# Kernel tuning notes

Hardware: AMD Instinct MI355X
Metric: run time of the kernel (lower is better)

Reference implementation:

```python
"""Hybrid decoder trunk: DEPTH post-norm (DeepNorm) layers with parallel head groups.

Each layer:
  mod = SiLU(c) @ W_mod + b_mod -> (shift, scale, gate) for the mixer and for the FFN
  h   = x * (1 + scale1) + shift1                          (adaLN modulation)
  p   = h @ W_in                                           (one combined input projection)
  head group A (512 ch, 8 channel groups): short gated conv  B * conv3(C * u)
  head group B (512 ch, 8 heads of 64):    RWKV-7 time mixing (data-dependent decay,
                                           vector in-context learning rate, delta-rule state)
  mix = concat(A, B) @ W_out                               (one output projection)
  x   = LayerNorm(alpha * x + (1 + gate1) * mix)
  h   = x * (1 + scale2) + shift2
  x   = LayerNorm(alpha * x + (1 + gate2) * SwiGLU(h))

Inputs: x (BATCH, SEQ, D_MODEL), c (BATCH, D_MODEL), per-layer parameters stacked on a
leading DEPTH axis. Output: (BATCH, SEQ, D_MODEL).
"""
import jax, jax.numpy as jnp
from jax import lax

D_MODEL = 1024
BATCH = 4
SEQ = 8192
DEPTH = 4

CONV_WIDTH = D_MODEL // 2
CONV_K = 3
RWKV_WIDTH = D_MODEL - CONV_WIDTH
HEAD_SIZE = 64
RWKV_HEADS = RWKV_WIDTH // HEAD_SIZE
D_DECAY_LORA = 64
D_AAA_LORA = 64
D_GATE_LORA = 128
D_FF = -(-8 * D_MODEL // (3 * 256)) * 256
N_MOD = 6
DEEPNORM_ALPHA = (2.0 * DEPTH) ** 0.25
DEEPNORM_BETA = (8.0 * DEPTH) ** -0.25
LN_EPS = 1e-5
GN_EPS = 64e-5

N_CONV_COLS = 3 * CONV_WIDTH
N_SHIFT_COLS = 3 * RWKV_WIDTH + D_DECAY_LORA + D_AAA_LORA + D_GATE_LORA
N_IN_COLS = N_CONV_COLS + N_SHIFT_COLS


def layer_norm(x, g, b):
    xf = x.astype(jnp.float32)
    mu = jnp.mean(xf, axis=-1, keepdims=True)
    var = jnp.mean(jnp.square(xf - mu), axis=-1, keepdims=True)
    y = (xf - mu) * lax.rsqrt(var + LN_EPS)
    return (y * g.astype(jnp.float32) + b.astype(jnp.float32)).astype(x.dtype)


def token_shift(p):
    return jnp.pad(p, ((0, 0), (1, 0), (0, 0)))[:, :-1, :]


def heads(t):
    return t.reshape(t.shape[:-1] + (RWKV_HEADS, HEAD_SIZE))


def short_conv_mixer(p_conv, conv_w):
    b_gate, c_gate, u = jnp.split(p_conv, 3, axis=-1)
    z = c_gate * u
    zc = lax.conv_general_dilated(
        z, conv_w.astype(z.dtype)[:, None, :], window_strides=(1,),
        padding=[(CONV_K - 1, 0)],
        dimension_numbers=('NWC', 'WIO', 'NWC'),
        feature_group_count=CONV_WIDTH)
    return b_gate * zc


def rwkv7_scan(r, decay, k, v, a_vec, b_vec):
    def step(state, inp):
        r_t, w_t, k_t, v_t, a_t, b_t = inp
        sa = jnp.einsum('bhvk,bhk->bhv', state, a_t)
        state = (state * w_t[:, :, None, :]
                 + sa[..., None] * b_t[:, :, None, :]
                 + v_t[..., None] * k_t[:, :, None, :])
        y_t = jnp.einsum('bhvk,bhk->bhv', state, r_t)
        return state, y_t
    xs = tuple(jnp.moveaxis(t, 1, 0) for t in (r, decay, k, v, a_vec, b_vec))
    bsz = r.shape[0]
    s0 = jnp.zeros((bsz, RWKV_HEADS, HEAD_SIZE, HEAD_SIZE), jnp.float32)
    _, ys = lax.scan(step, s0, xs)
    return jnp.moveaxis(ys, 0, 1)


def rwkv7_mixer(p_shift, mu_shift, w0, w_decay_up, a0, a_up, g_up, k_k, k_a, r_k, lnx_g, lnx_b):
    p = p_shift + mu_shift * (token_shift(p_shift) - p_shift)
    i1 = RWKV_WIDTH
    i2 = 2 * RWKV_WIDTH
    i3 = 3 * RWKV_WIDTH
    i4 = i3 + D_DECAY_LORA
    i5 = i4 + D_AAA_LORA
    r, k, v, w_lo, a_lo, g_lo = jnp.split(p, [i1, i2, i3, i4, i5], axis=-1)
    w_log = -jax.nn.softplus(-(w0 + jnp.tanh(w_lo) @ w_decay_up)) - 0.5
    decay = jnp.exp(-jnp.exp(w_log.astype(jnp.float32)))
    a = jax.nn.sigmoid(a0 + a_lo @ a_up)
    g = jax.nn.sigmoid(g_lo) @ g_up
    kk = heads((k * k_k).astype(jnp.float32))
    kk = kk * lax.rsqrt(jnp.maximum(jnp.sum(jnp.square(kk), -1, keepdims=True), 1e-24))
    k = k * (1.0 + (a - 1.0) * k_a)
    rh = heads(r).astype(jnp.float32)
    kh = heads(k).astype(jnp.float32)
    vh = heads(v).astype(jnp.float32)
    ah = heads(a).astype(jnp.float32)
    y = rwkv7_scan(rh, heads(decay), kh, vh, -kk, kk * ah)
    mu = jnp.mean(y, -1, keepdims=True)
    var = jnp.mean(jnp.square(y - mu), -1, keepdims=True)
    yn = (y - mu) * lax.rsqrt(var + GN_EPS)
    yn = yn.reshape(y.shape[:-2] + (RWKV_WIDTH,)) * lnx_g + lnx_b
    bonus = jnp.sum(rh * kh * r_k.astype(jnp.float32), -1, keepdims=True) * vh
    out = yn + bonus.reshape(y.shape[:-2] + (RWKV_WIDTH,))
    return (out * g).astype(p_shift.dtype)


def setup_inputs(seed: int = 0) -> dict:
    key = jax.random.key(seed)
    ks = jax.random.split(key, 24)

    def nrm(k, shape, scale):
        return jax.random.normal(k, shape, jnp.float32) * scale

    L, D = DEPTH, D_MODEL
    return {
        "x": nrm(ks[0], (BATCH, SEQ, D), 1.0),
        "c": nrm(ks[1], (BATCH, D), 1.0),
        "w_mod": nrm(ks[2], (L, D, N_MOD * D), 0.1 * D ** -0.5),
        "b_mod": nrm(ks[3], (L, N_MOD * D), 0.02),
        "w_in": nrm(ks[4], (L, D, N_IN_COLS), D ** -0.5),
        "conv_w": nrm(ks[5], (L, CONV_K, CONV_WIDTH), CONV_K ** -0.5),
        "mu_shift": jax.random.uniform(ks[6], (L, N_SHIFT_COLS), jnp.float32),
        "w0": jax.random.uniform(ks[7], (L, RWKV_WIDTH), jnp.float32, -5.0, -1.0),
        "w_decay_up": nrm(ks[8], (L, D_DECAY_LORA, RWKV_WIDTH), 0.1 * D_DECAY_LORA ** -0.5),
        "a0": nrm(ks[9], (L, RWKV_WIDTH), 0.1),
        "a_up": nrm(ks[10], (L, D_AAA_LORA, RWKV_WIDTH), 0.1 * D_AAA_LORA ** -0.5),
        "g_up": nrm(ks[11], (L, D_GATE_LORA, RWKV_WIDTH), D_GATE_LORA ** -0.5),
        "k_k": 0.85 + nrm(ks[12], (L, RWKV_WIDTH), 0.02),
        "k_a": 1.0 + nrm(ks[13], (L, RWKV_WIDTH), 0.02),
        "r_k": nrm(ks[14], (L, RWKV_HEADS, HEAD_SIZE), 0.1),
        "lnx_g": 1.0 + nrm(ks[15], (L, RWKV_WIDTH), 0.02),
        "lnx_b": nrm(ks[16], (L, RWKV_WIDTH), 0.02),
        "w_out": nrm(ks[17], (L, D, D), DEEPNORM_BETA * D ** -0.5),
        "ln1_g": 1.0 + nrm(ks[18], (L, D), 0.02),
        "ln1_b": nrm(ks[19], (L, D), 0.02),
        "w_ffn_in": nrm(ks[20], (L, D, 2 * D_FF), D ** -0.5),
        "w_ffn_out": nrm(ks[21], (L, D_FF, D), DEEPNORM_BETA * D_FF ** -0.5),
        "ln2_g": 1.0 + nrm(ks[22], (L, D), 0.02),
        "ln2_b": nrm(ks[23], (L, D), 0.02),
    }


def reference(x, c, w_mod, b_mod, w_in, conv_w, mu_shift, w0, w_decay_up, a0, a_up, g_up,
              k_k, k_a, r_k, lnx_g, lnx_b, w_out, ln1_g, ln1_b, w_ffn_in, w_ffn_out,
              ln2_g, ln2_b):
    silu_c = jax.nn.silu(c)
    for l in range(DEPTH):
        mod = silu_c @ w_mod[l] + b_mod[l]
        sh1, sc1, gt1, sh2, sc2, gt2 = [m[:, None, :] for m in jnp.split(mod, N_MOD, axis=-1)]

        h = x * (1.0 + sc1) + sh1
        p = h @ w_in[l]
        y_conv = short_conv_mixer(p[..., :N_CONV_COLS], conv_w[l])
        y_rwkv = rwkv7_mixer(p[..., N_CONV_COLS:], mu_shift[l], w0[l], w_decay_up[l], a0[l],
                             a_up[l], g_up[l], k_k[l], k_a[l], r_k[l], lnx_g[l], lnx_b[l])
        mix = jnp.concatenate([y_conv, y_rwkv], axis=-1) @ w_out[l]
        x = layer_norm(DEEPNORM_ALPHA * x + (1.0 + gt1) * mix, ln1_g[l], ln1_b[l])

        h = x * (1.0 + sc2) + sh2
        gate, up = jnp.split(h @ w_ffn_in[l], 2, axis=-1)
        f = (jax.nn.silu(gate) * up) @ w_ffn_out[l]
        x = layer_norm(DEEPNORM_ALPHA * x + (1.0 + gt2) * f, ln2_g[l], ln2_b[l])
    return x
```

## Files before the change

kernel.hip:

```cpp
#include <hip/hip_runtime.h>
#include <hip/hip_cooperative_groups.h>
#include <cstdio>
#include <cstdint>
namespace cg = cooperative_groups;
namespace pg8 {
#define PG8_LAS __attribute__((address_space(3)))
typedef unsigned short bf16_t;
typedef short bf16x8 __attribute__((ext_vector_type(8)));
typedef float f32x4 __attribute__((ext_vector_type(4)));
typedef unsigned u32x4 __attribute__((ext_vector_type(4)));
constexpr int BM = 256, BK = 64, HALF = 128, HTB = HALF * BK * 2  , STAGE_BYTES = 8 * HTB, NXCD = 8, WGM = 8;

__host__ __device__ __forceinline__ int lds_byte(int r, int c) { const int st = (r >> 4) * 2 + (c >> 5), rr = r & 15, cc = c & 31, ob = rr * 64 + cc * 2; return st * 1024 + (ob ^ (((ob >> 9) & 1) << 5)); }
__host__ __device__ __forceinline__ void stage_rc(int b, int& R, int& C) { const int st = b / 1024, sb = b % 1024, swz = sb ^ (((sb >> 9) & 1) << 5); R = (st >> 1) * 16 + swz / 64; C = (st & 1) * 32 + (swz % 64) / 2; }
__host__ __device__ __forceinline__ int perm32(int rho) { const int n = rho >> 4, i = rho & 15; return 8 * (i >> 2) + 4 * n + (i & 3); }

struct Unit { int pm, pn; };
struct Gemm { const bf16_t* A; const bf16_t* Bt; int M, N, K; };

struct StaticOrder {
    int nM, nN, nwg, G, c;
    __host__ __device__ void init(int M, int N, int G_, int c_) { nM = M / BM; nN = N / BM; nwg = nM * nN; G = G_; c = c_; }
    __host__ __device__ bool next(int i, Unit& u) const {
        const long L = (long)i * G + c; if (L >= nwg) return false;
// ... 9 lines not shown
struct EpiBf16 {
    static constexpr bool PERM = true, AFTER_DRAIN = false;
    bf16_t* O; int ldc;
    __device__ __forceinline__ void operator()(const f32x4 (&acc)[2][2][4][2], const Unit& u, int wr, int wc, int fr, int fq) const {
        const int row0 = u.pm * BM + wr * 64 + fr; const int col0 = u.pn * BM + wc * 32 + 8 * fq;
#pragma unroll
        for (int ai = 0; ai < 2; ++ai)
#pragma unroll
            for (int m = 0; m < 4; ++m) { bf16_t* rowp = O + (size_t)(row0 + ai * HALF + m * 16) * ldc + col0;
#pragma unroll
                for (int bj = 0; bj < 2; ++bj) { const f32x4 v0 = acc[ai][bj][m][0], v1 = acc[ai][bj][m][1];
                    u32x4 w; w.x = cvt_pk_bf16(v0[0], v0[1]); w.y = cvt_pk_bf16(v0[2], v0[3]); w.z = cvt_pk_bf16(v1[0], v1[1]); w.w = cvt_pk_bf16(v1[2], v1[3]);
                    *(u32x4*)(rowp + bj * HALF) = w; } }
    }
};
struct EpiRes {
    static constexpr bool PERM = true, AFTER_DRAIN = false;
    const float* xsrc; float* zdst; const float* gt; float alpha; const float* stats; const float* lng; const float* lnb;
    __device__ __forceinline__ void operator()(const f32x4 (&acc)[2][2][4][2], const Unit& u, int wr, int wc, int fr, int fq) const {
        typedef float f32x2e __attribute__((ext_vector_type(2)));
        const int row0 = u.pm * BM + wr * 64 + fr; const int col0 = u.pn * BM + wc * 32 + 8 * fq;
        const float* gtb = gt + (size_t)(u.pm >> 5) * 6144 + col0;
        const bool ln = stats != nullptr;
#pragma unroll
        for (int bj = 0; bj < 2; ++bj)
#pragma unroll
            for (int n = 0; n < 2; ++n) {
                const int co = bj * HALF + 4 * n;
                const f32x4 g = *(const f32x4*)(gtb + co) + 1.0f;
                f32x4 lg = {1.f, 1.f, 1.f, 1.f}, lb = {0.f, 0.f, 0.f, 0.f};
                if (ln) { lg = *(const f32x4*)(lng + col0 + co); lb = *(const f32x4*)(lnb + col0 + co); }
#pragma unroll
                for (int ai = 0; ai < 2; ++ai)
#pragma unroll
                    for (int m = 0; m < 4; ++m) { const int r = row0 + ai * HALF + m * 16; const size_t o = (size_t)r * 1024 + col0 + co;
                        f32x4 xv = *(const f32x4*)(xsrc + o);
                        if (ln) { const f32x2e st = *(const f32x2e*)(stats + 2 * (size_t)r); xv = (xv - st.x) * st.y * lg + lb; }
                        *(f32x4*)(zdst + o) = xv * alpha + g * acc[ai][bj][m][n]; }
            }
    }
};
struct EpiSwiGLU {
    static constexpr bool PERM = true, AFTER_DRAIN = false;
    bf16_t* O; int ldc;
    __device__ __forceinline__ void operator()(const f32x4 (&acc)[2][2][4][2], const Unit& u, int wr, int wc, int fr, int fq) const {
        const int row0 = u.pm * BM + wr * 64 + fr; const int col0 = u.pn * HALF + wc * 32 + 8 * fq;
#pragma unroll
        for (int ai = 0; ai < 2; ++ai)
#pragma unroll
            for (int m = 0; m < 4; ++m) { bf16_t* rowp = O + (size_t)(row0 + ai * HALF + m * 16) * ldc + col0;
                float r[8];
#pragma unroll
                for (int n = 0; n < 2; ++n)
#pragma unroll
// ... 119 lines not shown
#undef PG8_LDA
#undef PG8_LDB
#undef PG8_MMA
#undef PG8_WAIT_V
#undef PG8_WAIT_L
#undef PG8_BAR
#undef PG8_SCHED
}
}
constexpr int BATCH = 4, SEQ = 8192, D = 1024, DEPTH = 4, M = BATCH * SEQ;
constexpr int HS = 64, NH = 8, DFF = 2816, NIN = 3328, SHIFT0 = 1536, NLK = 256, NLN = 1536, NMOD = 6144;
constexpr float ALPHA = 1.681792830507429f;
constexpr float LN_EPS = 1e-5f, GN_EPS = 64e-5f;
constexpr int NWAVES = 8, NTHR = 512, LDS_BYTES = 147456;
constexpr size_t MiB = 1u << 20;
constexpr size_t WS_STATS = 1 * MiB + 512 * 1024;
constexpr size_t WS_MOD = 1 * MiB;
constexpr size_t WS_W = 2 * MiB, W_LAYER = 25 * MiB + 768 * 1024;
constexpr size_t WO_IN = 0, WO_LORA = 6 * MiB + 512 * 1024, WO_OUT = WO_LORA + 768 * 1024, WO_FI = WO_OUT + 2 * MiB, WO_FO = WO_FI + 11 * MiB;
constexpr size_t WS_H = 106 * MiB;
constexpr size_t WS_LORA = 106 * MiB;
constexpr size_t WS_MIX = 202 * MiB;
constexpr size_t WS_P = 266 * MiB;
constexpr size_t WS_ACT = 474 * MiB;
constexpr size_t WS_END = 490 * MiB;
static_assert(WO_FO + (size_t)D * DFF * 2 == W_LAYER && WS_W + DEPTH * W_LAYER <= WS_H && WS_LORA + (size_t)M * NLN * 2 <= WS_MIX && WS_P + (size_t)M * NIN * 2 <= WS_ACT, "ws map");

typedef unsigned short bf16;
typedef float f32x4 __attribute__((ext_vector_type(4)));
typedef unsigned u32x4 __attribute__((ext_vector_type(4)));
typedef unsigned u32x2 __attribute__((ext_vector_type(2)));
#define LAS __attribute__((address_space(3)))
__device__ __forceinline__ unsigned f2bf(float f) { unsigned u = __builtin_bit_cast(unsigned, f); return (u + 0x7fffu + ((u >> 16) & 1u)) >> 16; }
__device__ __forceinline__ unsigned pk2(float lo, float hi) { return f2bf(lo) | (f2bf(hi) << 16); }
__device__ __forceinline__ float bf2f(unsigned short v) { return __builtin_bit_cast(float, (unsigned)v << 16); }
__device__ __forceinline__ float bflo(unsigned w) { return __builtin_bit_cast(float, w << 16); }
__device__ __forceinline__ float bfhi(unsigned w) { return __builtin_bit_cast(float, w & 0xffff0000u); }
__device__ __forceinline__ float sigmoidf_(float x) { return __builtin_amdgcn_rcpf(1.0f + __expf(-x)); }
__device__ __forceinline__ float wave_sum(float v) {
#pragma unroll
    for (int o = 1; o < 64; o <<= 1) v += __shfl_xor(v, o);
// ... 62 lines not shown
        const int l = item / 96, jc = item % 96;
        const float* wp = KIN(I_WMOD) + ((size_t)l * D + wave * 128) * NMOD + jc * 64 + lane;
        float a0 = 0.f, a1 = 0.f, a2 = 0.f, a3 = 0.f;
#pragma unroll 8
        for (int i = 0; i < 128; ++i) { const float w = wp[(size_t)i * NMOD]; const int ii = wave * 128 + i;
            a0 += sc[ii] * w; a1 += sc[1024 + ii] * w; a2 += sc[2048 + ii] * w; a3 += sc[3072 + ii] * w; }
        red[(wave * 4 + 0) * 64 + lane] = a0; red[(wave * 4 + 1) * 64 + lane] = a1; red[(wave * 4 + 2) * 64 + lane] = a2; red[(wave * 4 + 3) * 64 + lane] = a3;
        __syncthreads();
        if (tid < 256) { const int bb = tid >> 6, ln = tid & 63; float s = 0.f;
#pragma unroll
            for (int w = 0; w < 8; ++w) s += red[(w * 4 + bb) * 64 + ln];
            MOD[(size_t)(l * BATCH + bb) * NMOD + jc * 64 + ln] = s + KIN(I_BMOD)[(size_t)l * NMOD + jc * 64 + ln]; }
        __syncthreads();
    }
}
template <bool LN, bool WRITE_H, bool WRITE_X> __device__ __forceinline__ void row_pass(const float* xin, float* xout, float* stats, bf16* H, const float* lg, const float* lb, const float* modsh, const float* modsc, int gw, int NGW, int lane) {
    for (int m = gw; m < M; m += NGW) {
        const f32x4* xr = (const f32x4*)(xin + (size_t)m * D) + lane;
        f32x4 v[4];
#pragma unroll
        for (int j = 0; j < 4; ++j) v[j] = xr[64 * j];
        if (LN) {
            float s = 0.f;
#pragma unroll
            for (int j = 0; j < 4; ++j) s += (v[j].x + v[j].y) + (v[j].z + v[j].w);
            const float mean = wave_sum(s) * (1.f / D); float s2 = 0.f;
#pragma unroll
            for (int j = 0; j < 4; ++j) { v[j] = v[j] - mean; s2 += (v[j].x * v[j].x + v[j].y * v[j].y) + (v[j].z * v[j].z + v[j].w * v[j].w); }
            const float rstd = 1.f / sqrtf(wave_sum(s2) * (1.f / D) + LN_EPS);
            f32x4* xo = (f32x4*)(xout + (size_t)m * D) + lane;
            if (!WRITE_X && lane == 0) { stats[2 * (size_t)m] = mean; stats[2 * (size_t)m + 1] = rstd; }
#pragma unroll
            for (int j = 0; j < 4; ++j) { const f32x4 g = ((const f32x4*)lg)[lane + 64 * j], bb = ((const f32x4*)lb)[lane + 64 * j]; v[j] = v[j] * rstd * g + bb; if (WRITE_X) xo[64 * j] = v[j]; }
        }
        if (WRITE_H) {
            const int b = m / SEQ;
            const f32x4* sh = (const f32x4*)(modsh + (size_t)b * NMOD) + lane; const f32x4* sc = (const f32x4*)(modsc + (size_t)b * NMOD) + lane;
            u32x2* ho = (u32x2*)(H + (size_t)m * D) + lane;
#pragma unroll
            for (int j = 0; j < 4; ++j) { const f32x4 h = v[j] * (sc[64 * j] + 1.0f) + sh[64 * j]; u32x2 o; o.x = pk2(h.x, h.y); o.y = pk2(h.z, h.w); ho[64 * j] = o; }
        }
    }
}
__device__ __forceinline__ void p2a_conv_act(const bf16* P, bf16* MIX, bf16* ACT, const float* convw, const float* mu, int gw, int NGW, int lane) {
    float cw[3][8];
#pragma unroll
    for (int k = 0; k < 3; ++k)
#pragma unroll
        for (int i = 0; i < 8; ++i) cw[k][i] = convw[k * 512 + lane * 8 + i];
    float mul[4];
#pragma unroll
    for (int i = 0; i < 4; ++i) mul[i] = mu[1536 + lane * 4 + i];
    for (int run = gw; run < M / 16; run += NGW) {
        const int m0 = run * 16, t0 = m0 % SEQ;
        float z1[8], z2[8], pl[4];
#pragma unroll
        for (int i = 0; i < 8; ++i) { z1[i] = 0.f; z2[i] = 0.f; }
#pragma unroll
        for (int i = 0; i < 4; ++i) pl[i] = 0.f;
        if (t0 > 0) {
            const bf16* p1 = P + (size_t)(m0 - 1) * NIN; const bf16* p2 = P + (size_t)(m0 - 2) * NIN;
            const u32x4 c1 = *(const u32x4*)(p1 + 512 + lane * 8), u1 = *(const u32x4*)(p1 + 1024 + lane * 8);
            const u32x4 c2 = *(const u32x4*)(p2 + 512 + lane * 8), u2 = *(const u32x4*)(p2 + 1024 + lane * 8);
#pragma unroll
            for (int q = 0; q < 4; ++q) { z1[2 * q] = bflo(c1[q]) * bflo(u1[q]); z1[2 * q + 1] = bfhi(c1[q]) * bfhi(u1[q]); z2[2 * q] = bflo(c2[q]) * bflo(u2[q]); z2[2 * q + 1] = bfhi(c2[q]) * bfhi(u2[q]); }
            const u32x2 l1 = *(const u32x2*)(p1 + 3072 + lane * 4);
            pl[0] = bflo(l1.x); pl[1] = bfhi(l1.x); pl[2] = bflo(l1.y); pl[3] = bfhi(l1.y);
        }
        for (int tt = 0; tt < 16; ++tt) {
            const bf16* p0 = P + (size_t)(m0 + tt) * NIN;
            const u32x4 bb = *(const u32x4*)(p0 + lane * 8), cc = *(const u32x4*)(p0 + 512 + lane * 8), uu = *(const u32x4*)(p0 + 1024 + lane * 8);
            const u32x2 ll = *(const u32x2*)(p0 + 3072 + lane * 4);
            float z0[8], bg[8], y[8];
#pragma unroll
            for (int q = 0; q < 4; ++q) { z0[2 * q] = bflo(cc[q]) * bflo(uu[q]); z0[2 * q + 1] = bfhi(cc[q]) * bfhi(uu[q]); bg[2 * q] = bflo(bb[q]); bg[2 * q + 1] = bfhi(bb[q]); }
#pragma unroll
            for (int i = 0; i < 8; ++i) { y[i] = bg[i] * (cw[0][i] * z2[i] + cw[1][i] * z1[i] + cw[2][i] * z0[i]); z2[i] = z1[i]; z1[i] = z0[i]; }
            u32x4 o; o.x = pk2(y[0], y[1]); o.y = pk2(y[2], y[3]); o.z = pk2(y[4], y[5]); o.w = pk2(y[6], y[7]);
            *(u32x4*)(MIX + (size_t)(m0 + tt) * D + lane * 8) = o;
            float cur[4] = {bflo(ll.x), bfhi(ll.x), bflo(ll.y), bfhi(ll.y)}, av[4];
#pragma unroll
            for (int i = 0; i < 4; ++i) { const float xs = cur[i] + mul[i] * (pl[i] - cur[i]); pl[i] = cur[i];
                av[i] = (lane < 16) ? tanhf(xs) : ((lane < 32) ? xs : sigmoidf_(xs)); }
            u32x2 oa; oa.x = pk2(av[0], av[1]); oa.y = pk2(av[2], av[3]);
            *(u32x2*)(ACT + (size_t)(m0 + tt) * NLK + lane * 4) = oa;
        }
    }
}
template <int CTRL, int RMASK> __device__ __forceinline__ float dpp_m(float v) { return __builtin_bit_cast(float, __builtin_amdgcn_update_dpp(0, __builtin_bit_cast(int, v), CTRL, RMASK, 0xf, true)); }
__device__ __forceinline__ float wave_total(float v) {
    v += dpp_m<0x111, 0xf>(v); v += dpp_m<0x112, 0xf>(v); v += dpp_m<0x114, 0xf>(v); v += dpp_m<0x118, 0xf>(v);
    v += dpp_m<0x142, 0xa>(v);
    v += dpp_m<0x143, 0xc>(v);
    return __builtin_bit_cast(float, __builtin_amdgcn_readlane(__builtin_bit_cast(int, v), 63));
}
typedef short s4v __attribute__((ext_vector_type(4)));
typedef float f32x2_t __attribute__((ext_vector_type(2)));
typedef __bf16 bf16x2_t __attribute__((ext_vector_type(2)));
typedef LAS unsigned short LB;
__device__ __forceinline__ unsigned cvtpk(float lo, float hi) { f32x2_t v = {lo, hi}; bf16x2_t b = __builtin_convertvector(v, bf16x2_t); return __builtin_bit_cast(unsigned, b); }
constexpr int LDT = 24, LDJ = 72;
constexpr int SZ_J = 16 * LDJ * 2, SZ_C = 64 * LDT * 2, SZ_S = 16 * LDT * 2;
constexpr int SL_AT = 0, SL_QE = SL_AT + SZ_J, SL_BPT = SL_QE + SZ_J, SL_KET = SL_BPT + SZ_C, SL_VT = SL_KET + SZ_C, SL_WV = SL_VT + SZ_C, SL_PC = SL_WV + SZ_S, SL_BON = SL_PC + 256, SLOT_BYTES = SL_BON + 64;
constexpr int SC_BT = 0, SC_KT = SC_BT + SZ_J, SC_RT = SC_KT + SZ_J, SC_ATT = SC_RT + SZ_J, SC_BTT = SC_ATT + SZ_C, SC_NP = SC_BTT + SZ_C, SC_NPT = SC_NP + SZ_S, SC_TM = SC_NPT + SZ_S, SC_TT = SC_TM + SZ_S,
              SC_NAKT = SC_TT + SZ_S, SC_MRB = SC_NAKT + SZ_S, SC_X = SC_MRB + SZ_S, SCR_BYTES = SC_X + SZ_S;
constexpr int CK_SLOTS = 0, CK_SCR = 4 * SLOT_BYTES, CK_YBUF = CK_SCR + 4 * SCR_BYTES, CK_END = CK_YBUF + 64 * 64 * 2;
static_assert(SLOT_BYTES % 16 == 0 && SCR_BYTES % 16 == 0 && CK_END <= LDS_BYTES, "chunked-scan LDS map");
__device__ __forceinline__ f32x4 mm16(const LB* A, int lda, const LB* BT, int ldb, f32x4 acc, int c, int q) {
    const s4v a = *(const LAS s4v*)(A + c * lda + 4 * q);
    const s4v b = *(const LAS s4v*)(BT + c * ldb + 4 * q);
    return __builtin_amdgcn_mfma_f32_16x16x16bf16_1k(a, b, acc, 0, 0, 0);
}
__device__ __forceinline__ f32x4 mm64(const LB* A, const LB* BT, int c, int q) {
    f32x4 acc = {0.f, 0.f, 0.f, 0.f};
#pragma unroll
// ... 265 lines not shown

constexpr int XB_ST_OFF = LDS_BYTES - 64;
static_assert(CK_END <= XB_ST_OFF && pg8::STAGE_BYTES <= XB_ST_OFF, "barrier LDS words clear of the phase scratch");
__global__ void __launch_bounds__(NTHR, 2) fwd_megakernel(Args a) {
    extern __shared__ __attribute__((aligned(16))) unsigned char lds_g[];
    cg::grid_group grid = cg::this_grid();
#define PHASE_IDS() int tid = threadIdx.x; asm volatile("" : "+v"(tid)); const int lane = tid & 63, wave = __builtin_amdgcn_readfirstlane(tid >> 6); const int G = gridDim.x, gw = blockIdx.x * NWAVES + wave, NGW = G * NWAVES; (void)lane; (void)gw; (void)NGW; (void)G
#define WSP(T, off) ((T*)(KWS() + (off)))
#define LDS_P ((PG8_LAS unsigned char*)lds_g)
    if (threadIdx.x == 0) { ((volatile LAS unsigned*)((LAS unsigned char*)lds_g + XB_ST_OFF))[0] = 0u; ((volatile LAS unsigned*)((LAS unsigned char*)lds_g + XB_ST_OFF))[1] = 0u; }
    __syncthreads();
    (void)xcd_barrier_post((unsigned*)KWS(), (volatile LAS unsigned*)((LAS unsigned char*)lds_g + XB_ST_OFF));
#define GSYNC() do { XcdBarrier b_; b_.bar = (unsigned*)KWS(); b_.x = xb_xcc_id(); b_.st = (volatile LAS unsigned*)((LAS unsigned char*)lds_g + XB_ST_OFF); xcd_barrier(b_); } while (0)
    { PHASE_IDS(); p0_mod(a, lds_g, tid, wave, lane); p0_weights(a, lds_g, gw, NGW, wave, lane); }
    grid.sync();
    { PHASE_IDS(); const float* MOD = WSP(const float, WS_MOD); row_pass<false, true, false>(KIN(I_X), nullptr, nullptr, WSP(bf16, WS_H), nullptr, nullptr, MOD + 0, MOD + 1024, gw, NGW, lane); }
    GSYNC();

    for (int l = 0; l < DEPTH; ++l) {
        { pg8::Gemm g{WSP(const bf16, WS_H), WSP(const bf16, WS_W + (size_t)l * W_LAYER + WO_IN), M, NIN, D}; pg8::StaticOrder S; S.init(M, NIN, (int)gridDim.x, (int)blockIdx.x); pg8::EpiBf16 E{WSP(bf16, WS_P), NIN};
          pg8::gemm_phase<pg8::EpiBf16, pg8::StaticOrder, true, true>(LDS_P, g, S, E); }
        GSYNC();
        { PHASE_IDS(); p2a_conv_act(WSP(const bf16, WS_P), WSP(bf16, WS_MIX), WSP(bf16, WS_ACT), KIN(I_CONVW) + (size_t)l * 3 * 512, KIN(I_MU) + (size_t)l * 1792, gw, NGW, lane); }
        GSYNC();
        { pg8::Gemm g{WSP(const bf16, WS_ACT), WSP(const bf16, WS_W + (size_t)l * W_LAYER + WO_LORA), M, NLN, NLK}; pg8::StaticOrder S; S.init(M, NLN, (int)gridDim.x, (int)blockIdx.x); pg8::EpiBf16 E{WSP(bf16, WS_LORA), NLN};
          pg8::gemm_phase<pg8::EpiBf16, pg8::StaticOrder, true, true>(LDS_P, g, S, E); }
        GSYNC();
        { PHASE_IDS(); p3_chunked<1>(l, lds_g, WSP(const bf16, WS_P), WSP(const bf16, WS_LORA), WSP(bf16, WS_MIX), WSP(float, WS_ACT), tid, wave, lane); }
        GSYNC();
        { PHASE_IDS(); p3_chunked<2>(l, lds_g, WSP(const bf16, WS_P), WSP(const bf16, WS_LORA), WSP(bf16, WS_MIX), WSP(float, WS_ACT), tid, wave, lane); }
        GSYNC();
        { pg8::Gemm g{WSP(const bf16, WS_MIX), WSP(const bf16, WS_W + (size_t)l * W_LAYER + WO_OUT), M, D, D}; pg8::StaticOrder S; S.init(M, D, (int)gridDim.x, (int)blockIdx.x);
          pg8::EpiRes E{l == 0 ? KIN(I_X) : (const float*)KOUT(), KOUT(), WSP(const float, WS_MOD) + (size_t)l * BATCH * NMOD + 2048, ALPHA,
                        l == 0 ? (const float*)nullptr : WSP(const float, WS_STATS), KIN(I_LN2G) + (size_t)(l > 0 ? l - 1 : 0) * D, KIN(I_LN2B) + (size_t)(l > 0 ? l - 1 : 0) * D};
          pg8::gemm_phase<pg8::EpiRes, pg8::StaticOrder, true, true>(LDS_P, g, S, E); }
        GSYNC();
        { PHASE_IDS(); const float* modl = WSP(const float, WS_MOD) + (size_t)l * BATCH * NMOD;
          row_pass<true, true, false>(KOUT(), KOUT(), WSP(float, WS_STATS), WSP(bf16, WS_H), KIN(I_LN1G) + (size_t)l * D, KIN(I_LN1B) + (size_t)l * D, modl + 3072, modl + 4096, gw, NGW, lane); }
        GSYNC();
        { pg8::Gemm g{WSP(const bf16, WS_H), WSP(const bf16, WS_W + (size_t)l * W_LAYER + WO_FI), M, 2 * DFF, D}; pg8::StaticOrder S; S.init(M, 2 * DFF, (int)gridDim.x, (int)blockIdx.x); pg8::EpiSwiGLU E{WSP(bf16, WS_P), DFF};
          pg8::gemm_phase<pg8::EpiSwiGLU, pg8::StaticOrder, true, true>(LDS_P, g, S, E); }
        GSYNC();
        { pg8::Gemm g{WSP(const bf16, WS_P), WSP(const bf16, WS_W + (size_t)l * W_LAYER + WO_FO), M, D, DFF}; pg8::StaticOrder S; S.init(M, D, (int)gridDim.x, (int)blockIdx.x);
          pg8::EpiRes E{(const float*)KOUT(), KOUT(), WSP(const float, WS_MOD) + (size_t)l * BATCH * NMOD + 5120, ALPHA, WSP(const float, WS_STATS), KIN(I_LN1G) + (size_t)l * D, KIN(I_LN1B) + (size_t)l * D};
          pg8::gemm_phase<pg8::EpiRes, pg8::StaticOrder, true, true>(LDS_P, g, S, E); }
        GSYNC();
        { PHASE_IDS();
          if (l + 1 < DEPTH) { const float* modn = WSP(const float, WS_MOD) + (size_t)(l + 1) * BATCH * NMOD;
              row_pass<true, true, false>(KOUT(), KOUT(), WSP(float, WS_STATS), WSP(bf16, WS_H), KIN(I_LN2G) + (size_t)l * D, KIN(I_LN2B) + (size_t)l * D, modn + 0, modn + 1024, gw, NGW, lane); }
          else row_pass<true, false, true>(KOUT(), KOUT(), nullptr, nullptr, KIN(I_LN2G) + (size_t)l * D, KIN(I_LN2B) + (size_t)l * D, nullptr, nullptr, gw, NGW, lane); }
        if (l + 1 < DEPTH) GSYNC();
    }
}

extern "C" void kernel_launch(void* const* d_in, const int* in_sizes, int n_in, void* d_out, int out_size, void* d_ws, size_t ws_size, hipStream_t stream) {
    static int grid = 0;
    if (grid == 0) {
        if (n_in != 24 || out_size != M * D || ws_size < WS_END) { fprintf(stderr, "kernel_launch: unexpected problem (n_in %d out %d ws %zu)\n", n_in, out_size, ws_size); grid = -1; return; }
        int dev = 0, cus = 0, per_cu = 0;
        hipGetDevice(&dev); hipDeviceGetAttribute(&cus, hipDeviceAttributeMultiprocessorCount, dev);
        if (hipFuncSetAttribute((const void*)fwd_megakernel, hipFuncAttributeMaxDynamicSharedMemorySize, LDS_BYTES) != hipSuccess) { fprintf(stderr, "kernel_launch: hipFuncSetAttribute failed\n"); grid = -1; return; }
        if (hipOccupancyMaxActiveBlocksPerMultiprocessor(&per_cu, (const void*)fwd_megakernel, NTHR, LDS_BYTES) != hipSuccess || per_cu < 1) { fprintf(stderr, "kernel_launch: occupancy query says %d\n", per_cu); per_cu = 1; }
        (void)hipGetLastError();
        grid = cus;
        fprintf(stderr, "kernel_launch: grid %d (cus %d, per_cu %d)\n", grid, cus, per_cu);
// ... 11 lines not shown
```

Baseline: 5.728 ms.

## Store residual stream in fp16 and write normalized x back instead of deferred LN stats

The fp32 residual stream and its deferred per-row LayerNorm statistics are replaced by an fp16 residual buffer. Row passes now write the normalized x directly, and the residual GEMM epilogues read and write fp16 without reapplying LN. The mixer output buffer is moved into the output tensor's memory, and software prefetching of the next row is added to the row pass and conv kernels. This roughly halves residual-stream traffic at the cost of fp16 rounding of the residual state across layers, which risks accuracy loss or overflow.

```diff
diff --git a/kernel.hip b/kernel.hip
--- a/kernel.hip
+++ b/kernel.hip
@@ -3,6 +3,10 @@
 #include <cstdio>
 #include <cstdint>
 namespace cg = cooperative_groups;
+typedef _Float16 hf2_t __attribute__((ext_vector_type(2)));
+typedef float ff2_t __attribute__((ext_vector_type(2)));
+__device__ __forceinline__ unsigned pkh2(float lo, float hi) { ff2_t v = {lo, hi}; hf2_t h = __builtin_convertvector(v, hf2_t); return __builtin_bit_cast(unsigned, h); }
+__device__ __forceinline__ ff2_t uph2(unsigned w) { hf2_t h = __builtin_bit_cast(hf2_t, w); return __builtin_convertvector(h, ff2_t); }
 namespace pg8 {
 #define PG8_LAS __attribute__((address_space(3)))
 typedef unsigned short bf16_t;
@@ -47,30 +51,30 @@
                     *(u32x4*)(rowp + bj * HALF) = w; } }
     }
 };
-struct EpiRes {
+template <bool XF32> struct EpiRes {
     static constexpr bool PERM = true, AFTER_DRAIN = false;
-    const float* xsrc; float* zdst; const float* gt; float alpha; const float* stats; const float* lng; const float* lnb;
+    const void* xsrc; bf16_t* zdst; const float* gt; float alpha;
     __device__ __forceinline__ void operator()(const f32x4 (&acc)[2][2][4][2], const Unit& u, int wr, int wc, int fr, int fq) const {
-        typedef float f32x2e __attribute__((ext_vector_type(2)));
         const int row0 = u.pm * BM + wr * 64 + fr; const int col0 = u.pn * BM + wc * 32 + 8 * fq;
         const float* gtb = gt + (size_t)(u.pm >> 5) * 6144 + col0;
-        const bool ln = stats != nullptr;
+        f32x4 g[2][2];
 #pragma unroll
         for (int bj = 0; bj < 2; ++bj)
 #pragma unroll
-            for (int n = 0; n < 2; ++n) {
-                const int co = bj * HALF + 4 * n;
-                const f32x4 g = *(const f32x4*)(gtb + co) + 1.0f;
-                f32x4 lg = {1.f, 1.f, 1.f, 1.f}, lb = {0.f, 0.f, 0.f, 0.f};
-                if (ln) { lg = *(const f32x4*)(lng + col0 + co); lb = *(const f32x4*)(lnb + col0 + co); }
-#pragma unroll
-                for (int ai = 0; ai < 2; ++ai)
-#pragma unroll
-                    for (int m = 0; m < 4; ++m) { const int r = row0 + ai * HALF + m * 16; const size_t o = (size_t)r * 1024 + col0 + co;
-                        f32x4 xv = *(const f32x4*)(xsrc + o);
-                        if (ln) { const f32x2e st = *(const f32x2e*)(stats + 2 * (size_t)r); xv = (xv - st.x) * st.y * lg + lb; }
-                        *(f32x4*)(zdst + o) = xv * alpha + g * acc[ai][bj][m][n]; }
-            }
+            for (int n = 0; n < 2; ++n) g[bj][n] = *(const f32x4*)(gtb + bj * HALF + 4 * n) + 1.0f;
+#pragma unroll
+        for (int ai = 0; ai < 2; ++ai)
+#pragma unroll
+            for (int m = 0; m < 4; ++m) { const size_t ro = (size_t)(row0 + ai * HALF + m * 16) * 1024 + col0;
+#pragma unroll
+                for (int bj = 0; bj < 2; ++bj) { const size_t o = ro + bj * HALF;
+                    f32x4 x0, x1;
+                    if (XF32) { x0 = *(const f32x4*)((const float*)xsrc + o); x1 = *(const f32x4*)((const float*)xsrc + o + 4); }
+                    else { const u32x4 xw = *(const u32x4*)((const bf16_t*)xsrc + o); const ff2_t a0 = uph2(xw.x), a1 = uph2(xw.y), a2 = uph2(xw.z), a3 = uph2(xw.w);
+                        x0 = (f32x4){a0.x, a0.y, a1.x, a1.y}; x1 = (f32x4){a2.x, a2.y, a3.x, a3.y}; }
+                    const f32x4 z0 = x0 * alpha + g[bj][0] * acc[ai][bj][m][0], z1 = x1 * alpha + g[bj][1] * acc[ai][bj][m][1];
+                    u32x4 w; w.x = pkh2(z0[0], z0[1]); w.y = pkh2(z0[2], z0[3]); w.z = pkh2(z1[0], z1[1]); w.w = pkh2(z1[2], z1[3]);
+                    *(u32x4*)(zdst + o) = w; } }
     }
 };
 struct EpiSwiGLU {
@@ -220,17 +224,16 @@
 constexpr float LN_EPS = 1e-5f, GN_EPS = 64e-5f;
 constexpr int NWAVES = 8, NTHR = 512, LDS_BYTES = 147456;
 constexpr size_t MiB = 1u << 20;
-constexpr size_t WS_STATS = 1 * MiB + 512 * 1024;
 constexpr size_t WS_MOD = 1 * MiB;
 constexpr size_t WS_W = 2 * MiB, W_LAYER = 25 * MiB + 768 * 1024;
 constexpr size_t WO_IN = 0, WO_LORA = 6 * MiB + 512 * 1024, WO_OUT = WO_LORA + 768 * 1024, WO_FI = WO_OUT + 2 * MiB, WO_FO = WO_FI + 11 * MiB;
 constexpr size_t WS_H = 106 * MiB;
 constexpr size_t WS_LORA = 106 * MiB;
-constexpr size_t WS_MIX = 202 * MiB;
+constexpr size_t WS_XZ = 202 * MiB;
 constexpr size_t WS_P = 266 * MiB;
 constexpr size_t WS_ACT = 474 * MiB;
 constexpr size_t WS_END = 490 * MiB;
-static_assert(WO_FO + (size_t)D * DFF * 2 == W_LAYER && WS_W + DEPTH * W_LAYER <= WS_H && WS_LORA + (size_t)M * NLN * 2 <= WS_MIX && WS_P + (size_t)M * NIN * 2 <= WS_ACT, "ws map");
+static_assert(WO_FO + (size_t)D * DFF * 2 == W_LAYER && WS_W + DEPTH * W_LAYER <= WS_H && WS_LORA + (size_t)M * NLN * 2 <= WS_XZ && WS_P + (size_t)M * NIN * 2 <= WS_ACT, "ws map");
 
 typedef unsigned short bf16;
 typedef float f32x4 __attribute__((ext_vector_type(4)));
@@ -323,79 +326,9 @@
         __syncthreads();
     }
 }
-template <bool LN, bool WRITE_H, bool WRITE_X> __device__ __forceinline__ void row_pass(const float* xin, float* xout, float* stats, bf16* H, const float* lg, const float* lb, const float* modsh, const float* modsc, int gw, int NGW, int lane) {
-    for (int m = gw; m < M; m += NGW) {
-        const f32x4* xr = (const f32x4*)(xin + (size_t)m * D) + lane;
-        f32x4 v[4];
-#pragma unroll
-        for (int j = 0; j < 4; ++j) v[j] = xr[64 * j];
-        if (LN) {
-            float s = 0.f;
-#pragma unroll
-            for (int j = 0; j < 4; ++j) s += (v[j].x + v[j].y) + (v[j].z + v[j].w);
-            const float mean = wave_sum(s) * (1.f / D); float s2 = 0.f;
-#pragma unroll
-            for (int j = 0; j < 4; ++j) { v[j] = v[j] - mean; s2 += (v[j].x * v[j].x + v[j].y * v[j].y) + (v[j].z * v[j].z + v[j].w * v[j].w); }
-            const float rstd = 1.f / sqrtf(wave_sum(s2) * (1.f / D) + LN_EPS);
-            f32x4* xo = (f32x4*)(xout + (size_t)m * D) + lane;
-            if (!WRITE_X && lane == 0) { stats[2 * (size_t)m] = mean; stats[2 * (size_t)m + 1] = rstd; }
-#pragma unroll
-            for (int j = 0; j < 4; ++j) { const f32x4 g = ((const f32x4*)lg)[lane + 64 * j], bb = ((const f32x4*)lb)[lane + 64 * j]; v[j] = v[j] * rstd * g + bb; if (WRITE_X) xo[64 * j] = v[j]; }
-        }
-        if (WRITE_H) {
-            const int b = m / SEQ;
-            const f32x4* sh = (const f32x4*)(modsh + (size_t)b * NMOD) + lane; const f32x4* sc = (const f32x4*)(modsc + (size_t)b * NMOD) + lane;
-            u32x2* ho = (u32x2*)(H + (size_t)m * D) + lane;
-#pragma unroll
-            for (int j = 0; j < 4; ++j) { const f32x4 h = v[j] * (sc[64 * j] + 1.0f) + sh[64 * j]; u32x2 o; o.x = pk2(h.x, h.y); o.y = pk2(h.z, h.w); ho[64 * j] = o; }
-        }
-    }
-}
-__device__ __forceinline__ void p2a_conv_act(const bf16* P, bf16* MIX, bf16* ACT, const float* convw, const float* mu, int gw, int NGW, int lane) {
-    float cw[3][8];
-#pragma unroll
-    for (int k = 0; k < 3; ++k)
-#pragma unroll
-        for (int i = 0; i < 8; ++i) cw[k][i] = convw[k * 512 + lane * 8 + i];
-    float mul[4];
-#pragma unroll
-    for (int i = 0; i < 4; ++i) mul[i] = mu[1536 + lane * 4 + i];
-    for (int run = gw; run < M / 16; run += NGW) {
-        const int m0 = run * 16, t0 = m0 % SEQ;
-        float z1[8], z2[8], pl[4];
-#pragma unroll
-        for (int i = 0; i < 8; ++i) { z1[i] = 0.f; z2[i] = 0.f; }
-#pragma unroll
-        for (int i = 0; i < 4; ++i) pl[i] = 0.f;
-        if (t0 > 0) {
-            const bf16* p1 = P + (size_t)(m0 - 1) * NIN; const bf16* p2 = P + (size_t)(m0 - 2) * NIN;
-            const u32x4 c1 = *(const u32x4*)(p1 + 512 + lane * 8), u1 = *(const u32x4*)(p1 + 1024 + lane * 8);
-            const u32x4 c2 = *(const u32x4*)(p2 + 512 + lane * 8), u2 = *(const u32x4*)(p2 + 1024 + lane * 8);
-#pragma unroll
-            for (int q = 0; q < 4; ++q) { z1[2 * q] = bflo(c1[q]) * bflo(u1[q]); z1[2 * q + 1] = bfhi(c1[q]) * bfhi(u1[q]); z2[2 * q] = bflo(c2[q]) * bflo(u2[q]); z2[2 * q + 1] = bfhi(c2[q]) * bfhi(u2[q]); }
-            const u32x2 l1 = *(const u32x2*)(p1 + 3072 + lane * 4);
-            pl[0] = bflo(l1.x); pl[1] = bfhi(l1.x); pl[2] = bflo(l1.y); pl[3] = bfhi(l1.y);
-        }
-        for (int tt = 0; tt < 16; ++tt) {
-            const bf16* p0 = P + (size_t)(m0 + tt) * NIN;
-            const u32x4 bb = *(const u32x4*)(p0 + lane * 8), cc = *(const u32x4*)(p0 + 512 + lane * 8), uu = *(const u32x4*)(p0 + 1024 + lane * 8);
-            const u32x2 ll = *(const u32x2*)(p0 + 3072 + lane * 4);
-            float z0[8], bg[8], y[8];
-#pragma unroll
-            for (int q = 0; q < 4; ++q) { z0[2 * q] = bflo(cc[q]) * bflo(uu[q]); z0[2 * q + 1] = bfhi(cc[q]) * bfhi(uu[q]); bg[2 * q] = bflo(bb[q]); bg[2 * q + 1] = bfhi(bb[q]); }
-#pragma unroll
-            for (int i = 0; i < 8; ++i) { y[i] = bg[i] * (cw[0][i] * z2[i] + cw[1][i] * z1[i] + cw[2][i] * z0[i]); z2[i] = z1[i]; z1[i] = z0[i]; }
-            u32x4 o; o.x = pk2(y[0], y[1]); o.y = pk2(y[2], y[3]); o.z = pk2(y[4], y[5]); o.w = pk2(y[6], y[7]);
-            *(u32x4*)(MIX + (size_t)(m0 + tt) * D + lane * 8) = o;
-            float cur[4] = {bflo(ll.x), bfhi(ll.x), bflo(ll.y), bfhi(ll.y)}, av[4];
-#pragma unroll
-            for (int i = 0; i < 4; ++i) { const float xs = cur[i] + mul[i] * (pl[i] - cur[i]); pl[i] = cur[i];
-                av[i] = (lane < 16) ? tanhf(xs) : ((lane < 32) ? xs : sigmoidf_(xs)); }
-            u32x2 oa; oa.x = pk2(av[0], av[1]); oa.y = pk2(av[2], av[3]);
-            *(u32x2*)(ACT + (size_t)(m0 + tt) * NLK + lane * 4) = oa;
-        }
-    }
-}
+typedef float f32x2_t __attribute__((ext_vector_type(2)));
+typedef __bf16 bf16x2_t __attribute__((ext_vector_type(2)));
+__device__ __forceinline__ unsigned cvtpk(float lo, float hi) { f32x2_t v = {lo, hi}; bf16x2_t b = __builtin_convertvector(v, bf16x2_t); return __builtin_bit_cast(unsigned, b); }
 template <int CTRL, int RMASK> __device__ __forceinline__ float dpp_m(float v) { return __builtin_bit_cast(float, __builtin_amdgcn_update_dpp(0, __builtin_bit_cast(int, v), CTRL, RMASK, 0xf, true)); }
 __device__ __forceinline__ float wave_total(float v) {
     v += dpp_m<0x111, 0xf>(v); v += dpp_m<0x112, 0xf>(v); v += dpp_m<0x114, 0xf>(v); v += dpp_m<0x118, 0xf>(v);
@@ -403,11 +336,89 @@
     v += dpp_m<0x143, 0xc>(v);
     return __builtin_bit_cast(float, __builtin_amdgcn_readlane(__builtin_bit_cast(int, v), 63));
 }
+template <bool LN, bool WRITE_H, bool IN16, int XOUT> __device__ __forceinline__ void row_pass(const void* xin, void* xout, bf16* H, const float* lg, const float* lb, const float* modsh, const float* modsc, int gw, int NGW, int lane) {
+    f32x4 nx[4]; u32x2 nw[4];
+#define RP_LOAD(row) do { if (IN16) { const u32x2* xr_ = (const u32x2*)((const bf16*)xin + (size_t)(row) * D) + lane; _Pragma("unroll") for (int j_ = 0; j_ < 4; ++j_) nw[j_] = xr_[64 * j_]; } \
+        else { const f32x4* xr_ = (const f32x4*)((const float*)xin + (size_t)(row) * D) + lane; _Pragma("unroll") for (int j_ = 0; j_ < 4; ++j_) nx[j_] = xr_[64 * j_]; } } while (0)
+    if (gw < M) RP_LOAD(gw);
+    for (int m = gw; m < M; m += NGW) {
+        f32x4 v[4];
+#pragma unroll
+        for (int j = 0; j < 4; ++j) { if (IN16) { const ff2_t a0 = uph2(nw[j].x), a1 = uph2(nw[j].y); v[j] = (f32x4){a0.x, a0.y, a1.x, a1.y}; } else v[j] = nx[j]; }
+        if (m + NGW < M) RP_LOAD(m + NGW);
+        if (LN) {
+            float s = 0.f;
+#pragma unroll
+            for (int j = 0; j < 4; ++j) s += (v[j].x + v[j].y) + (v[j].z + v[j].w);
+            const float mean = wave_total(s) * (1.f / D); float s2 = 0.f;
+#pragma unroll
+            for (int j = 0; j < 4; ++j) { v[j] = v[j] - mean; s2 += (v[j].x * v[j].x + v[j].y * v[j].y) + (v[j].z * v[j].z + v[j].w * v[j].w); }
+            const float rstd = 1.f / sqrtf(wave_total(s2) * (1.f / D) + LN_EPS);
+#pragma unroll
+            for (int j = 0; j < 4; ++j) { const f32x4 g = ((const f32x4*)lg)[lane + 64 * j], bb = ((const f32x4*)lb)[lane + 64 * j]; v[j] = v[j] * rstd * g + bb;
+                if (XOUT == 2) ((f32x4*)((float*)xout + (size_t)m * D) + lane)[64 * j] = v[j];
+                if (XOUT == 1) { u32x2 o; o.x = pkh2(v[j].x, v[j].y); o.y = pkh2(v[j].z, v[j].w); ((u32x2*)((bf16*)xout + (size_t)m * D) + lane)[64 * j] = o; } }
+        }
+        if (WRITE_H) {
+            const int b = m / SEQ;
+            const f32x4* sh = (const f32x4*)(modsh + (size_t)b * NMOD) + lane; const f32x4* sc = (const f32x4*)(modsc + (size_t)b * NMOD) + lane;
+            u32x2* ho = (u32x2*)(H + (size_t)m * D) + lane;
+#pragma unroll
+            for (int j = 0; j < 4; ++j) { const f32x4 h = v[j] * (sc[64 * j] + 1.0f) + sh[64 * j]; u32x2 o; o.x = cvtpk(h.x, h.y); o.y = cvtpk(h.z, h.w); ho[64 * j] = o; }
+        }
+    }
+#undef RP_LOAD
+}
+__device__ __forceinline__ void p2a_conv_act(const bf16* P, bf16* MIX, bf16* ACT, const float* convw, const float* mu, int gw, int NGW, int lane) {
+    float cw[3][8];
+#pragma unroll
+    for (int k = 0; k < 3; ++k)
+#pragma unroll
+        for (int i = 0; i < 8; ++i) cw[k][i] = convw[k * 512 + lane * 8 + i];
+    float mul[4];
+#pragma unroll
+    for (int i = 0; i < 4; ++i) mul[i] = mu[1536 + lane * 4 + i];
+    for (int run = gw; run < M / 16; run += NGW) {
+        const int m0 = run * 16, t0 = m0 % SEQ;
+        float z1[8], z2[8], pl[4];
+#pragma unroll
+        for (int i = 0; i < 8; ++i) { z1[i] = 0.f; z2[i] = 0.f; }
+#pragma unroll
+        for (int i = 0; i < 4; ++i) pl[i] = 0.f;
+        if (t0 > 0) {
+            const bf16* p1 = P + (size_t)(m0 - 1) * NIN; const bf16* p2 = P + (size_t)(m0 - 2) * NIN;
+            const u32x4 c1 = *(const u32x4*)(p1 + 512 + lane * 8), u1 = *(const u32x4*)(p1 + 1024 + lane * 8);
+            const u32x4 c2 = *(const u32x4*)(p2 + 512 + lane * 8), u2 = *(const u32x4*)(p2 + 1024 + lane * 8);
+#pragma unroll
+            for (int q = 0; q < 4; ++q) { z1[2 * q] = bflo(c1[q]) * bflo(u1[q]); z1[2 * q + 1] = bfhi(c1[q]) * bfhi(u1[q]); z2[2 * q] = bflo(c2[q]) * bflo(u2[q]); z2[2 * q + 1] = bfhi(c2[q]) * bfhi(u2[q]); }
+            const u32x2 l1 = *(const u32x2*)(p1 + 3072 + lane * 4);
+            pl[0] = bflo(l1.x); pl[1] = bfhi(l1.x); pl[2] = bflo(l1.y); pl[3] = bfhi(l1.y);
+        }
+        u32x4 nbb, ncc, nuu; u32x2 nll;
+        { const bf16* p0 = P + (size_t)m0 * NIN; nbb = *(const u32x4*)(p0 + lane * 8); ncc = *(const u32x4*)(p0 + 512 + lane * 8); nuu = *(const u32x4*)(p0 + 1024 + lane * 8); nll = *(const u32x2*)(p0 + 3072 + lane * 4); }
+#pragma unroll 2
+        for (int tt = 0; tt < 16; ++tt) {
+            const u32x4 bb = nbb, cc = ncc, uu = nuu; const u32x2 ll = nll;
+            if (tt + 1 < 16) { const bf16* p0 = P + (size_t)(m0 + tt + 1) * NIN;
+                nbb = *(const u32x4*)(p0 + lane * 8); ncc = *(const u32x4*)(p0 + 512 + lane * 8); nuu = *(const u32x4*)(p0 + 1024 + lane * 8); nll = *(const u32x2*)(p0 + 3072 + lane * 4); }
+            float z0[8], bg[8], y[8];
+#pragma unroll
+            for (int q = 0; q < 4; ++q) { z0[2 * q] = bflo(cc[q]) * bflo(uu[q]); z0[2 * q + 1] = bfhi(cc[q]) * bfhi(uu[q]); bg[2 * q] = bflo(bb[q]); bg[2 * q + 1] = bfhi(bb[q]); }
+#pragma unroll
+            for (int i = 0; i < 8; ++i) { y[i] = bg[i] * (cw[0][i] * z2[i] + cw[1][i] * z1[i] + cw[2][i] * z0[i]); z2[i] = z1[i]; z1[i] = z0[i]; }
+            u32x4 o; o.x = pk2(y[0], y[1]); o.y = pk2(y[2], y[3]); o.z = pk2(y[4], y[5]); o.w = pk2(y[6], y[7]);
+            *(u32x4*)(MIX + (size_t)(m0 + tt) * D + lane * 8) = o;
+            float cur[4] = {bflo(ll.x), bfhi(ll.x), bflo(ll.y), bfhi(ll.y)}, av[4];
+#pragma unroll
+            for (int i = 0; i < 4; ++i) { const float xs = cur[i] + mul[i] * (pl[i] - cur[i]); pl[i] = cur[i];
+                av[i] = (lane < 16) ? tanhf(xs) : ((lane < 32) ? xs : sigmoidf_(xs)); }
+            u32x2 oa; oa.x = pk2(av[0], av[1]); oa.y = pk2(av[2], av[3]);
+            *(u32x2*)(ACT + (size_t)(m0 + tt) * NLK + lane * 4) = oa;
+        }
+    }
+}
 typedef short s4v __attribute__((ext_vector_type(4)));
-typedef float f32x2_t __attribute__((ext_vector_type(2)));
-typedef __bf16 bf16x2_t __attribute__((ext_vector_type(2)));
 typedef LAS unsigned short LB;
-__device__ __forceinline__ unsigned cvtpk(float lo, float hi) { f32x2_t v = {lo, hi}; bf16x2_t b = __builtin_convertvector(v, bf16x2_t); return __builtin_bit_cast(unsigned, b); }
 constexpr int LDT = 24, LDJ = 72;
 constexpr int SZ_J = 16 * LDJ * 2, SZ_C = 64 * LDT * 2, SZ_S = 16 * LDT * 2;
 constexpr int SL_AT = 0, SL_QE = SL_AT + SZ_J, SL_BPT = SL_QE + SZ_J, SL_KET = SL_BPT + SZ_C, SL_VT = SL_KET + SZ_C, SL_WV = SL_VT + SZ_C, SL_PC = SL_WV + SZ_S, SL_BON = SL_PC + 256, SLOT_BYTES = SL_BON + 64;
@@ -703,41 +714,42 @@
 #define GSYNC() do { XcdBarrier b_; b_.bar = (unsigned*)KWS(); b_.x = xb_xcc_id(); b_.st = (volatile LAS unsigned*)((LAS unsigned char*)lds_g + XB_ST_OFF); xcd_barrier(b_); } while (0)
     { PHASE_IDS(); p0_mod(a, lds_g, tid, wave, lane); p0_weights(a, lds_g, gw, NGW, wave, lane); }
     grid.sync();
-    { PHASE_IDS(); const float* MOD = WSP(const float, WS_MOD); row_pass<false, true, false>(KIN(I_X), nullptr, nullptr, WSP(bf16, WS_H), nullptr, nullptr, MOD + 0, MOD + 1024, gw, NGW, lane); }
+    { PHASE_IDS(); const float* MOD = WSP(const float, WS_MOD); row_pass<false, true, false, 0>(KIN(I_X), nullptr, WSP(bf16, WS_H), nullptr, nullptr, MOD + 0, MOD + 1024, gw, NGW, lane); }
     GSYNC();
 
     for (int l = 0; l < DEPTH; ++l) {
         { pg8::Gemm g{WSP(const bf16, WS_H), WSP(const bf16, WS_W + (size_t)l * W_LAYER + WO_IN), M, NIN, D}; pg8::StaticOrder S; S.init(M, NIN, (int)gridDim.x, (int)blockIdx.x); pg8::EpiBf16 E{WSP(bf16, WS_P), NIN};
           pg8::gemm_phase<pg8::EpiBf16, pg8::StaticOrder, true, true>(LDS_P, g, S, E); }
         GSYNC();
-        { PHASE_IDS(); p2a_conv_act(WSP(const bf16, WS_P), WSP(bf16, WS_MIX), WSP(bf16, WS_ACT), KIN(I_CONVW) + (size_t)l * 3 * 512, KIN(I_MU) + (size_t)l * 1792, gw, NGW, lane); }
+        { PHASE_IDS(); p2a_conv_act(WSP(const bf16, WS_P), ((bf16*)KOUT()), WSP(bf16, WS_ACT), KIN(I_CONVW) + (size_t)l * 3 * 512, KIN(I_MU) + (size_t)l * 1792, gw, NGW, lane); }
         GSYNC();
         { pg8::Gemm g{WSP(const bf16, WS_ACT), WSP(const bf16, WS_W + (size_t)l * W_LAYER + WO_LORA), M, NLN, NLK}; pg8::StaticOrder S; S.init(M, NLN, (int)gridDim.x, (int)blockIdx.x); pg8::EpiBf16 E{WSP(bf16, WS_LORA), NLN};
           pg8::gemm_phase<pg8::EpiBf16, pg8::StaticOrder, true, true>(LDS_P, g, S, E); }
         GSYNC();
-        { PHASE_IDS(); p3_chunked<1>(l, lds_g, WSP(const bf16, WS_P), WSP(const bf16, WS_LORA), WSP(bf16, WS_MIX), WSP(float, WS_ACT), tid, wave, lane); }
-        GSYNC();
-        { PHASE_IDS(); p3_chunked<2>(l, lds_g, WSP(const bf16, WS_P), WSP(const bf16, WS_LORA), WSP(bf16, WS_MIX), WSP(float, WS_ACT), tid, wave, lane); }
-        GSYNC();
-        { pg8::Gemm g{WSP(const bf16, WS_MIX), WSP(const bf16, WS_W + (size_t)l * W_LAYER + WO_OUT), M, D, D}; pg8::StaticOrder S; S.init(M, D, (int)gridDim.x, (int)blockIdx.x);
-          pg8::EpiRes E{l == 0 ? KIN(I_X) : (const float*)KOUT(), KOUT(), WSP(const float, WS_MOD) + (size_t)l * BATCH * NMOD + 2048, ALPHA,
-                        l == 0 ? (const float*)nullptr : WSP(const float, WS_STATS), KIN(I_LN2G) + (size_t)(l > 0 ? l - 1 : 0) * D, KIN(I_LN2B) + (size_t)(l > 0 ? l - 1 : 0) * D};
-          pg8::gemm_phase<pg8::EpiRes, pg8::StaticOrder, true, true>(LDS_P, g, S, E); }
+        { PHASE_IDS(); p3_chunked<1>(l, lds_g, WSP(const bf16, WS_P), WSP(const bf16, WS_LORA), ((bf16*)KOUT()), WSP(float, WS_ACT), tid, wave, lane); }
+        GSYNC();
+        { PHASE_IDS(); p3_chunked<2>(l, lds_g, WSP(const bf16, WS_P), WSP(const bf16, WS_LORA), ((bf16*)KOUT()), WSP(float, WS_ACT), tid, wave, lane); }
+        GSYNC();
+        { pg8::Gemm g{((const bf16*)KOUT()), WSP(const bf16, WS_W + (size_t)l * W_LAYER + WO_OUT), M, D, D}; pg8::StaticOrder S; S.init(M, D, (int)gridDim.x, (int)blockIdx.x);
+          if (l == 0) { pg8::EpiRes<true> E{KIN(I_X), WSP(bf16, WS_XZ), WSP(const float, WS_MOD) + (size_t)l * BATCH * NMOD + 2048, ALPHA};
+              pg8::gemm_phase<pg8::EpiRes<true>, pg8::StaticOrder, true, true>(LDS_P, g, S, E); }
+          else { pg8::EpiRes<false> E{WSP(const bf16, WS_XZ), WSP(bf16, WS_XZ), WSP(const float, WS_MOD) + (size_t)l * BATCH * NMOD + 2048, ALPHA};
+              pg8::gemm_phase<pg8::EpiRes<false>, pg8::StaticOrder, true, true>(LDS_P, g, S, E); } }
         GSYNC();
         { PHASE_IDS(); const float* modl = WSP(const float, WS_MOD) + (size_t)l * BATCH * NMOD;
-          row_pass<true, true, false>(KOUT(), KOUT(), WSP(float, WS_STATS), WSP(bf16, WS_H), KIN(I_LN1G) + (size_t)l * D, KIN(I_LN1B) + (size_t)l * D, modl + 3072, modl + 4096, gw, NGW, lane); }
+          row_pass<true, true, true, 1>(WSP(const bf16, WS_XZ), WSP(bf16, WS_XZ), WSP(bf16, WS_H), KIN(I_LN1G) + (size_t)l * D, KIN(I_LN1B) + (size_t)l * D, modl + 3072, modl + 4096, gw, NGW, lane); }
         GSYNC();
         { pg8::Gemm g{WSP(const bf16, WS_H), WSP(const bf16, WS_W + (size_t)l * W_LAYER + WO_FI), M, 2 * DFF, D}; pg8::StaticOrder S; S.init(M, 2 * DFF, (int)gridDim.x, (int)blockIdx.x); pg8::EpiSwiGLU E{WSP(bf16, WS_P), DFF};
           pg8::gemm_phase<pg8::EpiSwiGLU, pg8::StaticOrder, true, true>(LDS_P, g, S, E); }
         GSYNC();
         { pg8::Gemm g{WSP(const bf16, WS_P), WSP(const bf16, WS_W + (size_t)l * W_LAYER + WO_FO), M, D, DFF}; pg8::StaticOrder S; S.init(M, D, (int)gridDim.x, (int)blockIdx.x);
-          pg8::EpiRes E{(const float*)KOUT(), KOUT(), WSP(const float, WS_MOD) + (size_t)l * BATCH * NMOD + 5120, ALPHA, WSP(const float, WS_STATS), KIN(I_LN1G) + (size_t)l * D, KIN(I_LN1B) + (size_t)l * D};
-          pg8::gemm_phase<pg8::EpiRes, pg8::StaticOrder, true, true>(LDS_P, g, S, E); }
+          pg8::EpiRes<false> E{WSP(const bf16, WS_XZ), WSP(bf16, WS_XZ), WSP(const float, WS_MOD) + (size_t)l * BATCH * NMOD + 5120, ALPHA};
+          pg8::gemm_phase<pg8::EpiRes<false>, pg8::StaticOrder, true, true>(LDS_P, g, S, E); }
         GSYNC();
         { PHASE_IDS();
           if (l + 1 < DEPTH) { const float* modn = WSP(const float, WS_MOD) + (size_t)(l + 1) * BATCH * NMOD;
-              row_pass<true, true, false>(KOUT(), KOUT(), WSP(float, WS_STATS), WSP(bf16, WS_H), KIN(I_LN2G) + (size_t)l * D, KIN(I_LN2B) + (size_t)l * D, modn + 0, modn + 1024, gw, NGW, lane); }
-          else row_pass<true, false, true>(KOUT(), KOUT(), nullptr, nullptr, KIN(I_LN2G) + (size_t)l * D, KIN(I_LN2B) + (size_t)l * D, nullptr, nullptr, gw, NGW, lane); }
+              row_pass<true, true, true, 1>(WSP(const bf16, WS_XZ), WSP(bf16, WS_XZ), WSP(bf16, WS_H), KIN(I_LN2G) + (size_t)l * D, KIN(I_LN2B) + (size_t)l * D, modn + 0, modn + 1024, gw, NGW, lane); }
+          else row_pass<true, false, true, 2>(WSP(const bf16, WS_XZ), KOUT(), nullptr, KIN(I_LN2G) + (size_t)l * D, KIN(I_LN2B) + (size_t)l * D, nullptr, nullptr, gw, NGW, lane); }
         if (l + 1 < DEPTH) GSYNC();
     }
 }
```

New measurement: 5.272 ms. 8.0% less time.
